# Kernel optimization log

Measured on AMD Instinct MI355X. Metric: run time of the kernel, lower is better.

The kernel has to match this reference:

```python
import jax, jax.numpy as jnp
from jax import lax
import numpy as np

D_MODEL = 2048
BATCH = 8
SEQ = 2048
DEPTH = 4

GRID_W = 64
CTX_LEN = 256
EPS = 1e-6

CONV_W = 4
CONV_LEFT = 2

LRU_WIDTH = D_MODEL // 2
LRU_BLOCKS = 16
LRU_BLOCK = LRU_WIDTH // LRU_BLOCKS
LRU_C = 8.0

HEAD_DIM = 128
ATT_HEADS = D_MODEL // 256
ATT_KV_HEADS = 2
ATT_GROUP = ATT_HEADS // ATT_KV_HEADS
ATT_WIDTH = ATT_HEADS * HEAD_DIM
KV_WIDTH = ATT_KV_HEADS * HEAD_DIM
WINDOW = 128
ATT_BLOCK = 128
ROPE_THETA = 10000.0

SSD_WIDTH = D_MODEL // 2
SSD_HEAD_DIM = 64
SSD_HEADS = SSD_WIDTH // SSD_HEAD_DIM
SSD_GROUPS = 2
SSD_HPG = SSD_HEADS // SSD_GROUPS
SSD_STATE = 128
SSD_CHUNK = 128
SSD_BC = SSD_GROUPS * SSD_STATE
SSD_CONV_CH = SSD_WIDTH + 2 * SSD_BC

MIX_WIDTH = LRU_WIDTH + ATT_WIDTH + SSD_WIDTH
IN_SIZES = (LRU_WIDTH, LRU_WIDTH, ATT_WIDTH, KV_WIDTH, KV_WIDTH, ATT_WIDTH, SSD_CONV_CH, SSD_WIDTH, SSD_HEADS)
IN_WIDTH = sum(IN_SIZES)


def rmsnorm(x, w):
    xf = x.astype(jnp.float32)
    y = xf * lax.rsqrt(jnp.mean(xf * xf, axis=-1, keepdims=True) + EPS)
    return (y * w.astype(jnp.float32)).astype(x.dtype)


def modulation(cond, ada_w, ada_b):
    m = jax.nn.silu(cond) @ ada_w + ada_b
    return jnp.split(m, 3, axis=-1)


def split_cols(p):
    idx, acc = [], 0
    for s in IN_SIZES[:-1]:
        acc += s
        idx.append(acc)
    return jnp.split(p, idx, axis=-1)


def dwconv_centred(x, w, b):
    ch = x.shape[-1]
    y = lax.conv_general_dilated(x, w[:, None, :], window_strides=(1,),
                                 padding=[(CONV_LEFT, CONV_W - 1 - CONV_LEFT)],
                                 dimension_numbers=('NWC', 'WIO', 'NWC'),
                                 feature_group_count=ch)
    return y + b


def maybe_flip(t, rev):
    return jnp.flip(t, axis=1) if rev else t


def rope_2d(n_lat):
    rows = n_lat // GRID_W
    row = jnp.repeat(jnp.arange(rows), GRID_W).astype(jnp.float32)
    col = jnp.tile(jnp.arange(GRID_W), rows).astype(jnp.float32)
    n_freq = HEAD_DIM // 4
    inv = ROPE_THETA ** (-jnp.arange(n_freq, dtype=jnp.float32) / n_freq)
    ang = jnp.concatenate([row[:, None] * inv, col[:, None] * inv], axis=-1)
    return jnp.cos(ang), jnp.sin(ang)


def apply_rope(x, cos, sin):
    x1, x2 = jnp.split(x, 2, axis=-1)
    c = cos[None, :, None, :].astype(x.dtype)
    s = sin[None, :, None, :].astype(x.dtype)
    return jnp.concatenate([x1 * c - x2 * s, x1 * s + x2 * c], axis=-1)


def linear_scan(a, b, reverse):
    def combine(l, r):
        al, bl = l
        ar, br = r
        return al * ar, ar * bl + br
    _, h = lax.associative_scan(combine, (a, b), axis=1, reverse=reverse)
    return h


def rglru_scan(xc, w_a, b_a, w_x, b_x, lam, h0, reverse):
    bsz, L, W = xc.shape
    xf = xc.astype(jnp.float32)
    xb = xf.reshape(bsz, L, LRU_BLOCKS, LRU_BLOCK)
    r = jax.nn.sigmoid(jnp.einsum('blhi,hij->blhj', xb, w_a.astype(jnp.float32)).reshape(bsz, L, W) + b_a)
    i = jax.nn.sigmoid(jnp.einsum('blhi,hij->blhj', xb, w_x.astype(jnp.float32)).reshape(bsz, L, W) + b_x)
    log_a = -LRU_C * r * jax.nn.softplus(-lam.astype(jnp.float32))
    a = jnp.exp(log_a)
    b = jnp.sqrt(-jnp.expm1(2.0 * log_a)) * (i * xf)
    first = L - 1 if reverse else 0
    b = b.at[:, first].add(a[:, first] * h0)
    h = linear_scan(a, b, reverse)
    h_last = h[:, 0] if reverse else h[:, -1]
    return h, h_last


def rglru_mixer(xc, xl, conv_w, conv_b, ga_w, ga_b, gx_w, gx_b, lam):
    xc = dwconv_centred(xc, conv_w, conv_b)
    xl = dwconv_centred(xl, conv_w, conv_b)
    bsz = xl.shape[0]
    outs_c, outs_l = [], []
    for d, rev in enumerate((False, True)):
        h0 = jnp.zeros((bsz, LRU_WIDTH), jnp.float32)
        h_c, hc_last = rglru_scan(xc, ga_w[d], ga_b[d], gx_w[d], gx_b[d], lam[d], h0, rev)
        h_l, _ = rglru_scan(xl, ga_w[d], ga_b[d], gx_w[d], gx_b[d], lam[d], hc_last, rev)
        outs_c.append(h_c)
        outs_l.append(h_l)
    return (outs_c[0] + outs_c[1]).astype(xc.dtype), (outs_l[0] + outs_l[1]).astype(xl.dtype)


def window_attention(qc, kc, vc, ql, kl, vl, sink):
    bsz, S = ql.shape[:2]
    C = kc.shape[1]
    nb = S // ATT_BLOCK
    scale = HEAD_DIM ** -0.5
    sink_f = sink.astype(jnp.float32).reshape(ATT_KV_HEADS, ATT_GROUP)
    qb = ql.reshape(bsz, nb, ATT_BLOCK, ATT_KV_HEADS, ATT_GROUP, HEAD_DIM)
    pad = ((0, 0), (ATT_BLOCK, ATT_BLOCK), (0, 0), (0, 0))
    kp = jnp.pad(kl, pad).reshape(bsz, nb + 2, ATT_BLOCK, ATT_KV_HEADS, HEAD_DIM)
    vp = jnp.pad(vl, pad).reshape(bsz, nb + 2, ATT_BLOCK, ATT_KV_HEADS, HEAD_DIM)
    kb = jnp.concatenate([kp[:, :-2], kp[:, 1:-1], kp[:, 2:]], axis=2)
    vb = jnp.concatenate([vp[:, :-2], vp[:, 1:-1], vp[:, 2:]], axis=2)
    s_lat = jnp.einsum('bnqkgd,bnjkd->bnkgqj', qb, kb).astype(jnp.float32) * scale
    s_ctx = jnp.einsum('bnqkgd,bckd->bnkgqc', qb, kc).astype(jnp.float32) * scale
    qpos = jnp.arange(nb)[:, None] * ATT_BLOCK + jnp.arange(ATT_BLOCK)[None]
    kpos = jnp.arange(nb)[:, None] * ATT_BLOCK - ATT_BLOCK + jnp.arange(3 * ATT_BLOCK)[None]
    rel = qpos[:, :, None] - kpos[:, None, :]
    valid = (jnp.abs(rel) <= WINDOW) & (kpos[:, None, :] >= 0) & (kpos[:, None, :] < S)
    s_lat = jnp.where(valid[None, :, None, None], s_lat, -jnp.inf)
    sink_l = jnp.broadcast_to(sink_f[None, None, :, :, None, None], s_lat.shape[:-1] + (1,))
    p = jax.nn.softmax(jnp.concatenate([s_lat, s_ctx, sink_l], axis=-1), axis=-1)
    nk = 3 * ATT_BLOCK
    p_lat = p[..., :nk].astype(vl.dtype)
    p_ctx = p[..., nk:nk + C].astype(vl.dtype)
    o_l = jnp.einsum('bnkgqj,bnjkd->bnqkgd', p_lat, vb) + jnp.einsum('bnkgqc,bckd->bnqkgd', p_ctx, vc)
    o_l = o_l.reshape(bsz, S, ATT_WIDTH)
    qcg = qc.reshape(bsz, C, ATT_KV_HEADS, ATT_GROUP, HEAD_DIM)
    s_cc = jnp.einsum('bqkgd,bckd->bkgqc', qcg, kc).astype(jnp.float32) * scale
    sink_c = jnp.broadcast_to(sink_f[None, :, :, None, None], s_cc.shape[:-1] + (1,))
    pc = jax.nn.softmax(jnp.concatenate([s_cc, sink_c], axis=-1), axis=-1)[..., :C].astype(vc.dtype)
    o_c = jnp.einsum('bkgqc,bckd->bqkgd', pc, vc).reshape(bsz, C, ATT_WIDTH)
    return o_c, o_l


def ssd_chunked(x, dt, A, Bm, Cm, h0):
    bsz, L = x.shape[:2]
    Q = SSD_CHUNK
    nc = L // Q
    G, R = SSD_GROUPS, SSD_HPG
    x = x.astype(jnp.float32).reshape(bsz, nc, Q, G, R, SSD_HEAD_DIM)
    dt = dt.reshape(bsz, nc, Q, G, R)
    Bm = Bm.astype(jnp.float32).reshape(bsz, nc, Q, G, SSD_STATE)
    Cm = Cm.astype(jnp.float32).reshape(bsz, nc, Q, G, SSD_STATE)
    Acs = jnp.cumsum(dt * A.reshape(G, R), axis=2)
    A_last = Acs[:, :, -1]
    seg = Acs[:, :, :, None] - Acs[:, :, None, :]
    tril = jnp.tril(jnp.ones((Q, Q), bool))[:, :, None, None]
    decay = jnp.exp(jnp.where(tril, seg, -jnp.inf))
    CB = jnp.einsum('bcign,bcjgn->bcijg', Cm, Bm)
    Wm = CB[..., None] * decay * dt[:, :, None]
    y_diag = jnp.einsum('bcijgr,bcjgrp->bcigrp', Wm, x)
    w_state = jnp.exp(A_last[:, :, None] - Acs) * dt
    states = jnp.einsum('bcjgn,bcjgrp->bcgrpn', Bm, x * w_state[..., None])
    def step(h, inp):
        dec, st = inp
        return jnp.exp(dec)[..., None, None] * h + st, h
    h_final, h_in = lax.scan(step, h0, (jnp.moveaxis(A_last, 1, 0), jnp.moveaxis(states, 1, 0)))
    h_in = jnp.moveaxis(h_in, 0, 1)
    y_off = jnp.einsum('bcign,bcgrpn->bcigrp', Cm, h_in) * jnp.exp(Acs)[..., None]
    y = (y_diag + y_off).reshape(bsz, L, SSD_HEADS, SSD_HEAD_DIM)
    return y, h_final


def ssd_prep(xbc, conv_w, conv_b):
    xbc = jax.nn.silu(dwconv_centred(xbc, conv_w, conv_b))
    xs, Bm, Cm = jnp.split(xbc, [SSD_WIDTH, SSD_WIDTH + SSD_BC], axis=-1)
    bsz, L = xs.shape[:2]
    return (xs.reshape(bsz, L, SSD_HEADS, SSD_HEAD_DIM),
            Bm.reshape(bsz, L, SSD_GROUPS, SSD_STATE),
            Cm.reshape(bsz, L, SSD_GROUPS, SSD_STATE))


def ssd_mixer(xbc_c, z_c, dt_c, xbc_l, z_l, dt_l, conv_w, conv_b, dt_bias, A_log, D_skip, norm_w):
    xc, Bc, Cc = ssd_prep(xbc_c, conv_w, conv_b)
    xl, Bl, Cl = ssd_prep(xbc_l, conv_w, conv_b)
    bsz = xl.shape[0]
    Df = D_skip.astype(jnp.float32)[:, None]
    y_c = Df * xc.astype(jnp.float32)
    y_l = Df * xl.astype(jnp.float32)
    for d, rev in enumerate((False, True)):
        A = -jnp.exp(A_log[d].astype(jnp.float32))
        dtc = jax.nn.softplus(dt_c.astype(jnp.float32) + dt_bias[d])
        dtl = jax.nn.softplus(dt_l.astype(jnp.float32) + dt_bias[d])
        h0 = jnp.zeros((bsz, SSD_GROUPS, SSD_HPG, SSD_HEAD_DIM, SSD_STATE), jnp.float32)
        yc_d, hc = ssd_chunked(maybe_flip(xc, rev), maybe_flip(dtc, rev), A,
                               maybe_flip(Bc, rev), maybe_flip(Cc, rev), h0)
        yl_d, _ = ssd_chunked(maybe_flip(xl, rev), maybe_flip(dtl, rev), A,
                              maybe_flip(Bl, rev), maybe_flip(Cl, rev), hc)
        y_c = y_c + maybe_flip(yc_d, rev)
        y_l = y_l + maybe_flip(yl_d, rev)
    y_c = y_c.reshape(bsz, -1, SSD_WIDTH).astype(xbc_c.dtype)
    y_l = y_l.reshape(bsz, -1, SSD_WIDTH).astype(xbc_l.dtype)
    return rmsnorm(y_c * jax.nn.silu(z_c), norm_w), rmsnorm(y_l * jax.nn.silu(z_l), norm_w)

# ... rest of the reference not shown
```

## Files before the change

kernel.hip:

```cpp
#include <hip/hip_runtime.h>
#include <hip/hip_cooperative_groups.h>
#include <cstdio>
#include <cstdint>
namespace cg = cooperative_groups;
#define DUP_X1A 0
#define DUP_X1B 0
#define DUP_ATT 0
#define DUP_X3A 0
#define DUP_X3B 0
#define DUP_G1 0
#define DUP_P0 0
#define DUP_NORM 0
#define DUP_SYNC 0
#define DUP_E1 0
#define E1SEL 0
#define DUP_SWEEP 0
#define DUP_STATES 0
#define DUP_FINAL 0
#define AMODE 0
#define FMODE 0
#define DUP_X1Q 0
#define DUP_ATTQ 0
#define DUP_X3Q 0

__device__ __forceinline__ int tidx() { int t = (int)threadIdx.x; asm volatile("" : "+v"(t)); return t; }

namespace pg8 {
#define PG8_LAS __attribute__((address_space(3)))
typedef unsigned short bf16_t;
typedef short bf16x8 __attribute__((ext_vector_type(8)));
typedef float f32x4 __attribute__((ext_vector_type(4)));
typedef unsigned u32x4 __attribute__((ext_vector_type(4)));
constexpr int BM = 256, BK = 64, HALF = 128, HTB = HALF * BK * 2  , STAGE_BYTES = 8 * HTB, NXCD = 8, WGM = 8;

__host__ __device__ __forceinline__ int lds_byte(int r, int c) { const int st = (r >> 4) * 2 + (c >> 5), rr = r & 15, cc = c & 31, ob = rr * 64 + cc * 2; return st * 1024 + (ob ^ (((ob >> 9) & 1) << 5)); }
__host__ __device__ __forceinline__ void stage_rc(int b, int& R, int& C) { const int st = b / 1024, sb = b % 1024, swz = sb ^ (((sb >> 9) & 1) << 5); R = (st >> 1) * 16 + swz / 64; C = (st & 1) * 32 + (swz % 64) / 2; }
__host__ __device__ __forceinline__ int perm32(int rho) { const int n = rho >> 4, i = rho & 15; return 8 * (i >> 2) + 4 * n + (i & 3); }

struct Unit { int pm, pn; };
struct Gemm { const bf16_t* A; const bf16_t* Bt; int M, N, K; };

struct Order {
    int nM, nN, nwg, G, c, skipctx;
    __device__ void init(int nM_, int nN_, int G_, int c_, int skip_) { nM = nM_; nN = nN_; nwg = nM * nN; G = G_; c = c_; skipctx = skip_; }
    __device__ bool next(int i, Unit& u) const {
        const long L = (long)i * G + c; if (L >= nwg) return false;
        int wgid = (int)L; { const int q = nwg / NXCD, r = nwg % NXCD, xcd = wgid % NXCD, off = wgid / NXCD; wgid = (xcd < r ? xcd * (q + 1) : r * (q + 1) + (xcd - r) * q) + off; }
// ... 294 lines not shown
        WS_GW(p)[idx] = f2bf(w[(size_t)((l * 2 + d) * 16 + j) * 4096 + i * 64 + o]);
    }
}

__device__ __forceinline__ const float* xrow_src(const Params& p, int l, int row) {
    const int b = row / TPB, t = row % TPB;
    if (l == 0) return t < 256 ? p.ctx + ((size_t)b * 256 + t) * DM : p.x + ((size_t)b * 2048 + (t - 256)) * DM;
    return WS_XB(p) + (size_t)row * DM;
}
__device__ __forceinline__ void norm_phase(const Params& p, int l, int G) {
    const int lane = tidx() & 63, wave = tidx() >> 6;
    bf16_t* U = WS_U(p);
    for (int row = blockIdx.x * 8 + wave; row < NTOK; row += G * 8) {
        const int b = row / TPB, t = row % TPB;
        const float* src = xrow_src(p, l, row);
        const float* md = WS_MOD(p) + (size_t)(l * 9 + (t < 256 ? 8 : b)) * 6144;
        f32x4 v[8]; float ss = 0.f;
#pragma unroll
        for (int j = 0; j < 8; ++j) { v[j] = *(const f32x4*)(src + 4 * lane + 256 * j); ss += v[j].x * v[j].x + v[j].y * v[j].y + v[j].z * v[j].z + v[j].w * v[j].w; }
        ss = wave_sum(ss);
        const float rstd = rsqrtf(ss * (1.f / 2048.f) + 1e-6f);
#pragma unroll
        for (int j = 0; j < 8; ++j) {
            const int col = 4 * lane + 256 * j;
            const f32x4 nw = *(const f32x4*)(p.norm_w + l * 2048 + col), sh = *(const f32x4*)(md + col), sc = *(const f32x4*)(md + 2048 + col);
            const f32x4 y = v[j] * rstd * nw * (sc + 1.f) + sh;
            u32x2 w; w.x = cvt_pk_bf16(y.x, y.y); w.y = cvt_pk_bf16(y.z, y.w);
            *(u32x2*)(U + (size_t)row * DM + col) = w;
        }
    }
}

struct EpiG1 {
    static constexpr bool PERM = false, AFTER_DRAIN = false;
    bf16_t* P;
    __device__ __forceinline__ void operator()(const f32x4 (&acc)[2][2][4][2], const pg8::Unit& u, int wr, int wc, int fr, int fq) const {
        const int row0 = u.pm * 256 + wr * 64 + fr, col0 = u.pn * 256 + wc * 32 + 4 * fq;
#pragma unroll
        for (int ai = 0; ai < 2; ++ai)
#pragma unroll
            for (int m = 0; m < 4; ++m) { bf16_t* rowp = P + (size_t)(row0 + ai * 128 + m * 16) * LDP + col0;
#pragma unroll
                for (int bj = 0; bj < 2; ++bj)
#pragma unroll
                    for (int n = 0; n < 2; ++n) { const f32x4 v = acc[ai][bj][m][n]; u32x2 w; w.x = cvt_pk_bf16(v.x, v.y); w.y = cvt_pk_bf16(v.z, v.w); *(u32x2*)(rowp + bj * 128 + n * 16) = w; } }
    }
};
struct EpiG2 {
    static constexpr bool PERM = false, AFTER_DRAIN = false;
    Params p; int l;
    __device__ __forceinline__ void operator()(const f32x4 (&acc)[2][2][4][2], const pg8::Unit& u, int wr, int wc, int fr, int fq) const {
        const int row0 = u.pm * 256 + wr * 64 + fr, col0 = u.pn * 256 + wc * 32 + 4 * fq;
#pragma unroll
        for (int ai = 0; ai < 2; ++ai)
#pragma unroll
            for (int m = 0; m < 4; ++m) {
                const int row = row0 + ai * 128 + m * 16, b = row / TPB, t = row % TPB;
                if (l == 3 && t < 256) continue;
                const float* xo = xrow_src(p, l, row);
                float* dst = (l == 3) ? p.out + ((size_t)b * 2048 + (t - 256)) * DM : WS_XB(p) + (size_t)row * DM;
                const float* gt = WS_MOD(p) + (size_t)(l * 9 + (t < 256 ? 8 : b)) * 6144 + 4096;
#pragma unroll
                for (int bj = 0; bj < 2; ++bj)
#pragma unroll
                    for (int n = 0; n < 2; ++n) { const int col = col0 + bj * 128 + n * 16; const f32x4 xv = *(const f32x4*)(xo + col), g = *(const f32x4*)(gt + col); *(f32x4*)(dst + col) = xv + g * acc[ai][bj][m][n]; }
            }
    }
};

__device__ __forceinline__ void qkprep_row(const Params& p, int l, int row, int lane) {
    const int t = row % TPB;
    bf16_t* rp = WS_P(p) + (size_t)row * LDP;
    float cs = 1.f, sn = 0.f;
    if (t >= 256) {
        const int s = t - 256, rr = s >> 6, cc = s & 63, f = lane & 31;
        const float inv = exp2f(-(float)f * (13.287712379549449f / 32.f));
        const float ang = (float)(lane < 32 ? rr : cc) * inv;
        cs = __cosf(ang); sn = __sinf(ang);
    }
#pragma unroll
    for (int slot = 0; slot < 10; ++slot) {
        const int col = slot < 8 ? C_Q + slot * 128 : C_K + (slot - 8) * 128;
        const float* w = slot < 8 ? p.att_q_norm + l * 128 : p.att_k_norm + l * 128;
        const float v1 = bf2f(rp[col + lane]), v2 = bf2f(rp[col + 64 + lane]);
        const float ss = wave_sum(v1 * v1 + v2 * v2);
        const float rstd = rsqrtf(ss * (1.f / 128.f) + 1e-6f);
        const float y1 = v1 * rstd * w[lane], y2 = v2 * rstd * w[64 + lane];
        float o1 = y1 * cs - y2 * sn, o2 = y1 * sn + y2 * cs;
        if (slot < 8) { o1 *= 0.08838834764831845f; o2 *= 0.08838834764831845f; }
        rp[col + lane] = f2bf(o1); rp[col + 64 + lane] = f2bf(o2);
    }
}

template <int D>
__device__ __forceinline__ void lru_sweep_item(const Params& p, int l, int item, unsigned char* shm) {
    const int tid = tidx(), lane = tid & 63, wave = tid >> 6, ch = tid & 63, seg = tid >> 6;
    const int j = item & 15, b = item >> 4;
    bf16_t* sX = (bf16_t*)shm; bf16_t* sW = (bf16_t*)(shm + 18432);
    float* sA = (float*)(shm + 36864); float* sB = (float*)(shm + 69632); float* sSA = (float*)(shm + 102400); float* sSB = (float*)(shm + 104448);
    bf16_t* sOut = (bf16_t*)(shm + 106496);
    const int mi = wave & 3, nj = wave >> 2, cl = nj * 32 + (lane & 31), cgl = j * 64 + cl;
    const float ba = p.lru_ga_b[(l * 2 + D) * 1024 + cgl], bx = p.lru_gx_b[(l * 2 + D) * 1024 + cgl], sp = softplusf(-p.lru_lambda[(l * 2 + D) * 1024 + cgl]);
    lds_barrier();
    {
        u32x4 wr2[2];
#pragma unroll
        for (int k = 0; k < 2; ++k) { const int idx = tid + k * 512; wr2[k] = *(const u32x4*)(WS_GW(p) + (size_t)(l * 16 + j) * 16384 + D * 8192 + idx * 8); }
#pragma unroll
        for (int k = 0; k < 2; ++k) { const int idx = tid + k * 512; *(u32x4*)(sW + (idx >> 3) * 72 + (idx & 7) * 8) = wr2[k]; }
    }
    u32x4 xr[2], lgr[2], hfr[2];
    {
        const size_t tok0 = (size_t)b * TPB + chunk_at(D, 0) * 128;
#pragma unroll
        for (int k = 0; k < 2; ++k) {
            const int idx = tid + k * 512;
            xr[k] = *(const u32x4*)(WS_LXC(p) + (tok0 + (idx >> 3)) * 1024 + j * 64 + (idx & 7) * 8);
            if (D == 1) { lgr[k] = *(const u32x4*)(WS_P(p) + (tok0 + (idx >> 3)) * LDP + C_LG + j * 64 + (idx & 7) * 8); hfr[k] = *(const u32x4*)(WS_MIX(p) + (tok0 + (idx >> 3)) * MIXW + j * 64 + (idx & 7) * 8); }
        }
    }
    float carry = 0.f;
#pragma unroll 1
    for (int pos = 0; pos < NCH; ++pos) {
        const size_t tok0 = (size_t)b * TPB + chunk_at(D, pos) * 128;
#pragma unroll
        for (int k = 0; k < 2; ++k) { const int idx = tid + k * 512; *(u32x4*)(sX + (idx >> 3) * 72 + (idx & 7) * 8) = xr[k]; }
        u32x4 lgc[2], hfc[2];
// ... 15 lines not shown
            mm32<64>(ga, sX + mi * 32 * 72, 72, sW + (nj * 32) * 72, 72, lane);
            mm32<64>(gx, sX + mi * 32 * 72, 72, sW + (64 + nj * 32) * 72, 72, lane);
#pragma unroll
            for (int r = 0; r < 16; ++r) {
                const int tl = mi * 32 + rowmap32(r, lane);
                const float rg = sigmf(ga[r] + ba), ig = sigmf(gx[r] + bx);
                const float a = __expf(-8.f * rg * sp), mult = __builtin_amdgcn_sqrtf(fmaxf(1.f - a * a, 0.f));
                const float xv = bf2f(sX[tl * 72 + cl]);
                sA[tl * 64 + cl] = a; sB[tl * 64 + cl] = mult * ig * xv;
            }
        }
        lds_barrier();
        {
            float A = 1.f, Bc = 0.f;
#pragma unroll
            for (int q = 0; q < 16; ++q) { const int tl = seg * 16 + (D == 0 ? q : 15 - q); const float a = sA[tl * 64 + ch], bb = sB[tl * 64 + ch]; A = a * A; Bc = a * Bc + bb; }
            sSA[seg * 64 + ch] = A; sSB[seg * 64 + ch] = Bc;
        }
        lds_barrier();
        {
            float h = carry, cn = carry;
            const int myord = D == 0 ? seg : 7 - seg;
#pragma unroll
            for (int s = 0; s < 8; ++s) { const int sg = D == 0 ? s : 7 - s; const float a = sSA[sg * 64 + ch], bb = sSB[sg * 64 + ch]; cn = a * cn + bb; if (s < myord) h = cn; }
            carry = cn;
#pragma unroll
            for (int q = 0; q < 16; ++q) { const int tl = seg * 16 + (D == 0 ? q : 15 - q); h = sA[tl * 64 + ch] * h + sB[tl * 64 + ch]; sOut[tl * 72 + ch] = f2bf(h); }
        }
        lds_barrier();
#pragma unroll
        for (int k = 0; k < 2; ++k) {
            const int idx = tid + k * 512, rr = idx >> 3, ck = idx & 7;
            const u32x4 hv = *(const u32x4*)(sOut + rr * 72 + ck * 8);
            bf16_t* dst = WS_MIX(p) + (tok0 + rr) * MIXW + j * 64 + ck * 8;
            if (D == 0) *(u32x4*)dst = hv;
            else {
                const f32x8 a = unpack8(hv), f = unpack8(hfc[k]), g = unpack8(lgc[k]);
                f32x8 o;
#pragma unroll
                for (int e = 0; e < 8; ++e) o[e] = (a[e] + f[e]) * siluf(g[e]);
                *(u32x4*)dst = pack8(o);
            }
        }
    }
}

__device__ __forceinline__ void prep_elem(const Params& p, int l, int G) {
    const int gt = (int)blockIdx.x * 512 + tidx(), NT = G * 512;
    constexpr int NI = NTOK * 192, U = 3;
    for (int base = gt; base < NI; base += NT * U) {
        u32x4 raw[U][4];
#pragma unroll
        for (int u = 0; u < U; ++u) {
            const int idx = base + u * NT;
            if (idx < NI) {
                const int tok = idx / 192, cgi = idx % 192, b = tok / TPB, t = tok % TPB;
                const int lo = t < 256 ? 0 : 256, hi = t < 256 ? 256 : TPB;
                const int col = cgi < 128 ? C_LX + cgi * 8 : C_XBC + 1024 + (cgi - 128) * 8;
                const bf16_t* src = WS_P(p) + (size_t)b * TPB * LDP + col;
#pragma unroll
                for (int k = 0; k < 4; ++k) { const int tt = t - 2 + k; raw[u][k] = (tt >= lo && tt < hi) ? *(const u32x4*)(src + (size_t)tt * LDP) : (u32x4){0u, 0u, 0u, 0u}; }
            }
        }
#pragma unroll
        for (int u = 0; u < U; ++u) {
            const int idx = base + u * NT;
            if (idx < NI) {
// ... 87 lines not shown
        { const PrepTile T = prep_tile_decode(p, it); prep_tile_finish(p, l, T, tid, raw, shm); }
        if (more) {
#pragma unroll
            for (int k = 0; k < 2; ++k)
#pragma unroll
                for (int q = 0; q < 4; ++q) raw[k][q] = nraw[k][q];
        }
    }
}
__device__ __forceinline__ void prep_dt_item(const Params& p, int l, int item) {
    const int tid = tidx();
    const int c = item % NCH, b = item / NCH;
    const int col32 = tid >> 4, h = col32 >> 1, d = col32 & 1, lane16 = tid & 15, seg = d == 0 ? lane16 : 15 - lane16;
    const float A = -__expf(p.ssd_A_log[(l * 2 + d) * 16 + h]), bias = p.ssd_dt_bias[(l * 2 + d) * 16 + h];
    const float* src = WS_DTP(p) + ((size_t)b * TPB + c * 128) * 16 + h;
    float dtv[8], cs[8], run = 0.f;
    float rawv[8];
#pragma unroll
    for (int q = 0; q < 8; ++q) { const int j = seg * 8 + (d == 0 ? q : 7 - q); rawv[q] = src[j * 16]; }
#pragma unroll
    for (int q = 0; q < 8; ++q) { dtv[q] = softplusf(rawv[q] + bias); run += dtv[q] * A; cs[q] = run; }
    float incl = run;
#pragma unroll
    for (int off = 1; off < 16; off <<= 1) { const float v = __shfl_up(incl, off, 16); if (lane16 >= off) incl += v; }
    const float excl = incl - run;
    float* dta = WS_DTA(p) + ((size_t)(b * 18 + c) * 128) * 32 + col32;
    float* acs = WS_ACS(p) + ((size_t)(b * 18 + c) * 128) * 32 + col32;
#pragma unroll
    for (int q = 0; q < 8; ++q) { const int j = seg * 8 + (d == 0 ? q : 7 - q); dta[j * 32] = dtv[q]; acs[j * 32] = cs[q] + excl; }
    if (lane16 == 15) WS_AL(p)[((b * 2 + d) * 18 + c) * 16 + h] = incl;
}
__device__ __forceinline__ void ssd_states_item(const Params& p, int l, int item, unsigned char* shm) {
    const int tid = tidx(), lane = tid & 63, wave = tid >> 6;
    const int g = item & 1, bc = item >> 1, c = bc % NCH, b = bc / NCH;
    bf16_t* sBT = (bf16_t*)shm; bf16_t* sXw = (bf16_t*)(shm + 34816);
    float* sDt = (float*)(shm + 69632); float* sAcs = (float*)(shm + 77824); bf16_t* sO = (bf16_t*)(shm + 86016); float* sWg = (float*)(shm + 120832);
    const bf16_t* xt = WS_SXT(p) + ((size_t)((b * 18 + c) * 16 + g * 8)) * 8192;
    const bf16_t* btp = WS_SBT(p) + ((size_t)((b * 18 + c) * 2 + g)) * 16384;
    lds_barrier();
    {
        const size_t o = ((size_t)(b * 18 + c) * 128 + (tid >> 2)) * 32 + g * 16 + (tid & 3) * 4;
        const f32x4 vdt = *(const f32x4*)(WS_DTA(p) + o), vac = *(const f32x4*)(WS_ACS(p) + o);
        u32x4 bt[4];
#pragma unroll
        for (int k = 0; k < 4; ++k) { const int idx = tid + k * 512; bt[k] = *(const u32x4*)(btp + (idx >> 4) * 128 + (idx & 15) * 8); }
        *(f32x4*)(sDt + (tid >> 2) * 16 + (tid & 3) * 4) = vdt; *(f32x4*)(sAcs + (tid >> 2) * 16 + (tid & 3) * 4) = vac;
#pragma unroll
        for (int k = 0; k < 4; ++k) { const int idx = tid + k * 512; *(u32x4*)(sBT + (idx >> 4) * 136 + (idx & 15) * 8) = bt[k]; }
    }
    u32x4 xr[2];
#pragma unroll
    for (int k = 0; k < 2; ++k) { const int idx = tid + k * 512; xr[k] = *(const u32x4*)(xt + (idx >> 4) * 128 + (idx & 15) * 8); }
    lds_barrier();
#pragma unroll
    for (int k = 0; k < 4; ++k) { const int idx = tid + k * 512, jj = idx >> 4, col = idx & 15; const float al = (col & 1) == 0 ? sAcs[127 * 16 + col] : sAcs[col]; sWg[col * 128 + jj] = __expf(al - sAcs[jj * 16 + col]) * sDt[jj * 16 + col]; }
#pragma unroll 1
    for (int hh = 0; hh < 8; ++hh) {
        const int h = g * 8 + hh;
        u32x4 xn[2] = {xr[0], xr[1]};
        if (hh < 7) {
#pragma unroll
            for (int k = 0; k < 2; ++k) { const int idx = tid + k * 512; xn[k] = *(const u32x4*)(xt + (size_t)(hh + 1) * 8192 + (idx >> 4) * 128 + (idx & 15) * 8); }
        }
        lds_barrier();
#pragma unroll
        for (int k = 0; k < 2; ++k) {
            const int idx = tid + k * 512, pp = idx >> 4, j8 = (idx & 15) * 8;
            const f32x8 xv = unpack8(xr[k]);
#pragma unroll
            for (int d = 0; d < 2; ++d) {
                const f32x4 w0 = *(const f32x4*)(sWg + (hh * 2 + d) * 128 + j8), w1 = *(const f32x4*)(sWg + (hh * 2 + d) * 128 + j8 + 4);
                f32x8 o;
                o[0] = xv[0] * w0.x; o[1] = xv[1] * w0.y; o[2] = xv[2] * w0.z; o[3] = xv[3] * w0.w; o[4] = xv[4] * w1.x; o[5] = xv[5] * w1.y; o[6] = xv[6] * w1.z; o[7] = xv[7] * w1.w;
                *(u32x4*)(sXw + d * 8704 + pp * 136 + j8) = pack8(o);
            }
        }
        lds_barrier();
        const int mi = wave & 1, nj = wave >> 1;
#pragma unroll
        for (int d = 0; d < 2; ++d) {
            f32x16 acc;
#pragma unroll
            for (int r = 0; r < 16; ++r) acc[r] = 0.f;
            mm32<128>(acc, sXw + d * 8704 + mi * 32 * 136, 136, sBT + nj * 32 * 136, 136, lane);
#pragma unroll
            for (int r = 0; r < 16; ++r) sO[d * 8704 + (mi * 32 + rowmap32(r, lane)) * 136 + nj * 32 + (lane & 31)] = f2bf(acc[r]);
        }
        lds_barrier();
#pragma unroll
        for (int d = 0; d < 2; ++d) {
            bf16_t* base = WS_ST(p) + ((size_t)((b * 2 + d) * 18 + c) * 16 + h) * 8192;
#pragma unroll
            for (int k = 0; k < 2; ++k) { const int idx = tid + k * 512; *(u32x4*)(base + idx * 8) = *(const u32x4*)(sO + d * 8704 + (idx >> 4) * 136 + (idx & 15) * 8); }
        }
        xr[0] = xn[0]; xr[1] = xn[1];
    }
}
__device__ __forceinline__ void ssd_recur_item(const Params& p, int item) {
    const int tid = tidx();
    const int d = item & 1, h = (item >> 1) & 15, b = item >> 5;
    u32x4 s0[NCH], s1[NCH]; float ev[NCH];
#pragma unroll
    for (int pos = 0; pos < NCH; ++pos) {
        const int c = chunk_at(d, pos);
        const bf16_t* ptr = WS_ST(p) + ((size_t)((b * 2 + d) * 18 + c) * 16 + h) * 8192 + tid * 16;
        s0[pos] = *(const u32x4*)ptr; s1[pos] = *(const u32x4*)(ptr + 8);
        ev[pos] = WS_AL(p)[((b * 2 + d) * 18 + c) * 16 + h];
    }
    f32x8 h0, h1;
#pragma unroll
    for (int e = 0; e < 8; ++e) { h0[e] = 0.f; h1[e] = 0.f; }
#pragma unroll
    for (int pos = 0; pos < NCH; ++pos) {
        const int c = chunk_at(d, pos);
        bf16_t* ptr = WS_ST(p) + ((size_t)((b * 2 + d) * 18 + c) * 16 + h) * 8192 + tid * 16;
        *(u32x4*)ptr = pack8(h0); *(u32x4*)(ptr + 8) = pack8(h1);
        const float e = __expf(ev[pos]);
        h0 = h0 * e + unpack8(s0[pos]); h1 = h1 * e + unpack8(s1[pos]);
    }
}
template <int MODE>
__device__ __forceinline__ void ssd_final_item(const Params& p, int l, int item, unsigned char* shm) {
    const int tid = tidx(), lane = tid & 63, wave = tid >> 6;
    const int g = item & 1, bc = item >> 1, c = bc % NCH, b = bc / NCH, t0 = c * 128;
    const size_t tok0 = (size_t)b * TPB + t0;
    bf16_t* sC = (bf16_t*)shm; bf16_t* sBW = (bf16_t*)(shm + 34816); bf16_t* sXT = (bf16_t*)(shm + 69632); bf16_t* sH = (bf16_t*)(shm + 87040);
    float* sDt = (float*)(shm + 104448); float* sAcs = (float*)(shm + 112640);
    bf16_t* sY = sBW;
    const bf16_t* xt = WS_SXT(p) + ((size_t)((b * 18 + c) * 16 + g * 8)) * 8192;
    const bf16_t* zt = WS_P(p) + tok0 * LDP + C_Z + g * 512;
    const bf16_t* hin0 = WS_ST(p) + ((size_t)((b * 2 + 0) * 18 + c) * 16 + g * 8) * 8192;
    const bf16_t* hin1 = WS_ST(p) + ((size_t)((b * 2 + 1) * 18 + c) * 16 + g * 8) * 8192;
    lds_barrier();
    u32x4 xr[2], zr[2], h0r[2];
    {
        const size_t o = ((size_t)(b * 18 + c) * 128 + (tid >> 2)) * 32 + g * 16 + (tid & 3) * 4;
        const f32x4 vdt = *(const f32x4*)(WS_DTA(p) + o), vac = *(const f32x4*)(WS_ACS(p) + o);
        u32x4 cr[4], br[4];
#pragma unroll
        for (int k = 0; k < 4; ++k) { const int idx = tid + k * 512; const bf16_t* s = WS_SBC(p) + (tok0 + (idx >> 4)) * 512 + g * 128 + (idx & 15) * 8; br[k] = *(const u32x4*)s; cr[k] = *(const u32x4*)(s + 256); }
#pragma unroll
        for (int k = 0; k < 2; ++k) {
            const int idx = tid + k * 512;
            xr[k] = *(const u32x4*)(xt + (idx >> 4) * 128 + (idx & 15) * 8);
            zr[k] = *(const u32x4*)(zt + (size_t)(idx >> 3) * LDP + (idx & 7) * 8);
            h0r[k] = *(const u32x4*)(hin0 + idx * 8);
        }
        *(f32x4*)(sDt + (tid >> 2) * 16 + (tid & 3) * 4) = vdt; *(f32x4*)(sAcs + (tid >> 2) * 16 + (tid & 3) * 4) = vac;
#pragma unroll
        for (int k = 0; k < 4; ++k) { const int idx = tid + k * 512; *(u32x4*)(sC + (idx >> 4) * 136 + (idx & 15) * 8) = cr[k]; *(u32x4*)(sBW + (idx >> 4) * 136 + (idx & 15) * 8) = br[k]; }
    }
    lds_barrier();
    const int cmi = wave >> 1, cnj0 = (wave & 1) * 2;
    f32x16 cb0, cb1;
#pragma unroll
    for (int r = 0; r < 16; ++r) { cb0[r] = 0.f; cb1[r] = 0.f; }
    mm32<128>(cb0, sC + cmi * 32 * 136, 136, sBW + cnj0 * 32 * 136, 136, lane);
    mm32<128>(cb1, sC + cmi * 32 * 136, 136, sBW + (cnj0 + 1) * 32 * 136, 136, lane);
    const int ymi = wave & 3, ynj = wave >> 2;
#pragma unroll 1
    for (int hh = 0; hh < 8; ++hh) {
        const int h = g * 8 + hh;
        lds_barrier();
#pragma unroll
        for (int k = 0; k < 2; ++k) { const int idx = tid + k * 512; *(u32x4*)(sXT + (idx >> 4) * 136 + (idx & 15) * 8) = xr[k]; *(u32x4*)(sH + (idx >> 4) * 136 + (idx & 15) * 8) = h0r[k]; }
        u32x4 h1r[2];
#pragma unroll
        for (int k = 0; k < 2; ++k) h1r[k] = *(const u32x4*)(hin1 + (size_t)hh * 8192 + (tid + k * 512) * 8);
        f32x16 yacc;
#pragma unroll
        for (int r = 0; r < 16; ++r) yacc[r] = 0.f;
#pragma unroll 1
        for (int d = 0; d < 2; ++d) {
            const int col = hh * 2 + d;
            if (d == 1) {
                lds_barrier();
#pragma unroll
                for (int k = 0; k < 2; ++k) { const int idx = tid + k * 512; *(u32x4*)(sH + (idx >> 4) * 136 + (idx & 15) * 8) = h1r[k]; }
            }
            if (MODE < 2) {
                float aci[16];
#pragma unroll
                for (int r = 0; r < 16; ++r) aci[r] = sAcs[(cmi * 32 + rowmap32(r, lane)) * 16 + col];
#pragma unroll
                for (int tt = 0; tt < 2; ++tt) {
                    const int jg = (cnj0 + tt) * 32 + (lane & 31);
                    const float acj = sAcs[jg * 16 + col], dtj = sDt[jg * 16 + col];
                    const int dj0 = jg - cmi * 32 - 4 * (lane >> 5), dj = d == 0 ? dj0 : -dj0;
#pragma unroll
                    for (int r = 0; r < 16; ++r) {
                        const int ro = (r & 3) + 8 * (r >> 2);
                        const int sd = d == 0 ? dj - ro : dj + ro;
                        float arg = aci[r] - acj; arg = sd <= 0 ? arg : -INFINITY;
                        const float cbv = tt == 0 ? cb0[r] : cb1[r];
                        sBW[(cmi * 32 + rowmap32(r, lane)) * 136 + jg] = f2bf(cbv * __expf(arg) * dtj);
                    }
                }
            }
            lds_barrier();
            f32x16 ad, ao;
#pragma unroll
            for (int r = 0; r < 16; ++r) { ad[r] = 0.f; ao[r] = 0.f; }
            if (MODE < 3) { mm32<128>(ad, sBW + ymi * 32 * 136, 136, sXT + ynj * 32 * 136, 136, lane);
            mm32<128>(ao, sC + ymi * 32 * 136, 136, sH + ynj * 32 * 136, 136, lane); }
#pragma unroll
            for (int r = 0; r < 16; ++r) { const int ig = ymi * 32 + rowmap32(r, lane); yacc[r] += ad[r] + __expf(sAcs[ig * 16 + col]) * ao[r]; }
            if (d == 0 && hh < 7) {
#pragma unroll
                for (int k = 0; k < 2; ++k) {
                    const int idx = tid + k * 512;
                    xr[k] = *(const u32x4*)(xt + (size_t)(hh + 1) * 8192 + (idx >> 4) * 128 + (idx & 15) * 8);
                    h0r[k] = *(const u32x4*)(hin0 + (size_t)(hh + 1) * 8192 + idx * 8);
                }
            }
        }
        const float Dh = p.ssd_D[l * 16 + h];
        const int pl = ynj * 32 + (lane & 31);
#pragma unroll
        for (int r = 0; r < 16; ++r) { const int ig = ymi * 32 + rowmap32(r, lane); yacc[r] += Dh * bf2f(sXT[pl * 136 + ig]); }
        lds_barrier();
#pragma unroll
        for (int r = 0; r < 16; ++r) { const int ig = ymi * 32 + rowmap32(r, lane); sY[ig * 72 + pl] = f2bf(yacc[r]); }
        lds_barrier();
#pragma unroll
        for (int k = 0; k < 2; ++k) {
            const int idx = tid + k * 512, rr = idx >> 3, pk = idx & 7;
            const f32x8 yv = unpack8(*(const u32x4*)(sY + rr * 72 + pk * 8)), zv = unpack8(zr[k]);
            f32x8 o;
#pragma unroll
            for (int e = 0; e < 8; ++e) o[e] = yv[e] * siluf(zv[e]);
            if (MODE < 1) *(u32x4*)(WS_MIX(p) + (tok0 + rr) * MIXW + 2048 + h * 64 + pk * 8) = pack8(o); else asm volatile("" :: "v"(o[0]), "v"(o[7]));
        }
        if (hh < 7) {
#pragma unroll
            for (int k = 0; k < 2; ++k) { const int idx = tid + k * 512; zr[k] = *(const u32x4*)(zt + (size_t)(idx >> 3) * LDP + (hh + 1) * 64 + (idx & 7) * 8); }
        }
    }
}
__device__ __forceinline__ void ssd_norm_phase(const Params& p, int l, int G) {
    const int lane = tidx() & 63, wave = tidx() >> 6;
    for (int row = blockIdx.x * 8 + wave; row < NTOK; row += G * 8) {
        bf16_t* rp = WS_MIX(p) + (size_t)row * MIXW + 2048;
        f32x8 v0 = unpack8(*(const u32x4*)(rp + lane * 8)), v1 = unpack8(*(const u32x4*)(rp + 512 + lane * 8));
        float ss = 0.f;
#pragma unroll
        for (int e = 0; e < 8; ++e) ss += v0[e] * v0[e] + v1[e] * v1[e];
        ss = wave_sum(ss);
        const float rstd = rsqrtf(ss * (1.f / 1024.f) + 1e-6f);
        const float* nw = p.ssd_norm_w + l * 1024;
#pragma unroll
        for (int e = 0; e < 8; ++e) { v0[e] = v0[e] * rstd * nw[lane * 8 + e]; v1[e] = v1[e] * rstd * nw[512 + lane * 8 + e]; }
        *(u32x4*)(rp + lane * 8) = pack8(v0); *(u32x4*)(rp + 512 + lane * 8) = pack8(v1);
    }
}

template <int MODE>
__device__ __forceinline__ void attn_item(const Params& p, int l, int item, unsigned char* shm) {
    const int tid = tidx(), lane = tid & 63, wave = tid >> 6, fr = lane & 15, fq = lane >> 4;
    const int hp = item & 3, bq = item >> 2, qblk = bq % NCH, b = bq / NCH, kh = hp >> 1;
    const bf16_t* P = WS_P(p);
    bf16_t* sK = (bf16_t*)shm; bf16_t* sVT = (bf16_t*)(shm + 34816); bf16_t* sPw = (bf16_t*)(shm + 69632) + wave * (2 * 16 * 136);
    const size_t tokq0 = (size_t)b * TPB + qblk * 128;
    bf16x8 aq[2][4];
#pragma unroll
    for (int hd = 0; hd < 2; ++hd)
#pragma unroll
// ... 203 lines not shown
    __syncthreads();
    unsigned* qctr = (unsigned*)(p.ws + OFF_BAR) + 3584;
    const XcdBarrier xb = xcd_barrier_post((unsigned*)(p.ws + OFF_BAR), (volatile LAS unsigned*)(shm + LDS_CTL));
    for (int rep = 0; rep < 1 + DUP_P0; ++rep) phase0(p, shm, G);
    grid.sync();
#pragma unroll 1
    for (int l = 0; l < 4; ++l) {
        for (int rep = 0; rep < 1 + DUP_NORM; ++rep) norm_phase(p, l, G);
        xcd_barrier(xb);
        {
            pg8::Gemm g{WS_U(p), WS_WTIN(p) + (size_t)l * 7424 * 2048, NTOK, 7168, 2048};
            pg8::Order S; S.init(72, 28, G, bid, 0);
            EpiG1 E{WS_P(p)};
            for (int rep = 0; rep < 1 + DUP_G1; ++rep) pg8::gemm_phase<EpiG1, pg8::Order>((PG8_LAS unsigned char*)shm, g, S, E);
            {
                const int tq = tidx(), wave = tq >> 6, lane = tq & 63, fr = lane & 15, fq = lane >> 4;
                for (int wu = bid * 8 + wave; wu < NTOK / 16; wu += G * 8) {
                    const bf16_t* ap = WS_U(p) + (size_t)(wu * 16 + fr) * 2048 + 8 * fq;
                    const bf16_t* bp = WS_WTIN(p) + ((size_t)l * 7424 + 7168 + fr) * 2048 + 8 * fq;
                    f32x4 acc = (f32x4){0.f, 0.f, 0.f, 0.f};
#pragma unroll 8
                    for (int kk = 0; kk < 64; ++kk) { const bf16x8 a = *(const bf16x8*)(ap + kk * 32), bq = *(const bf16x8*)(bp + kk * 32); acc = __builtin_amdgcn_mfma_f32_16x16x32_bf16(a, bq, acc, 0, 0, 0); }
#pragma unroll
                    for (int r = 0; r < 4; ++r) WS_DTP(p)[(size_t)(wu * 16 + fq * 4 + r) * 16 + fr] = acc[r];
                }
            }
        }
        for (int rep = 0; rep < 1 + DUP_SYNC; ++rep) xcd_barrier(xb);
        for (int rep = 0; rep < 1 + DUP_E1; ++rep) {
            if (rep == 0 || E1SEL == 0 || E1SEL == 1) for (int it = bid; it < 144; it += G) prep_dt_item(p, l, it);
            if (rep == 0 || E1SEL == 0 || E1SEL == 2) { __syncthreads(); prep_tiles(p, l, bid, G, shm); }
            if (rep == 0 || E1SEL == 0 || E1SEL == 3) prep_elem(p, l, G);
        }
        { const int tq = tidx(), wave = tq >> 6, lane = tq & 63; for (int row = bid * 8 + wave; row < NTOK; row += G * 8) qkprep_row(p, l, row, lane); }
        xcd_barrier(xb);
        QUEUE_LOOP(qctr + (l * 3 + 0) * 64, 128 + 288, { if (it < 128) lru_sweep_item<0>(p, l, it, shm); else ssd_states_item(p, l, it - 128, shm); });
#if DUP_SWEEP
        __syncthreads(); for (int it = bid; it < 128; it += G) lru_sweep_item<0>(p, l, it, shm);
#endif
#if DUP_STATES
        __syncthreads(); for (int it = bid; it < 256; it += G) ssd_states_item(p, l, it, shm);
#endif
        xcd_barrier(xb);
        QUEUE_LOOP(qctr + (l * 3 + 1) * 64, 256 + 576, { if (it < 256) ssd_recur_item(p, it); else attn_item<0>(p, l, it - 256, shm); });
#if DUP_ATTQ
        __syncthreads(); QUEUE_LOOP(qctr + (12 + l * 3 + 1) * 64, 576, { attn_item<AMODE>(p, l, it, shm); });
#endif
        xcd_barrier(xb);
        QUEUE_LOOP(qctr + (l * 3 + 2) * 64, 128 + 288, { if (it < 128) lru_sweep_item<1>(p, l, it, shm); else ssd_final_item<0>(p, l, it - 128, shm); });
#if DUP_FINAL
        __syncthreads(); for (int it = bid; it < 256; it += G) ssd_final_item<FMODE>(p, l, it, shm);
#endif
        xcd_barrier(xb);
#ifndef SK_X4
        ssd_norm_phase(p, l, G);
#endif
        xcd_barrier(xb);
        {
            pg8::Gemm g{WS_MIX(p), WS_WTOUT(p) + (size_t)l * 2048 * 3072, NTOK, 2048, 3072};
            pg8::Order S; S.init(l == 3 ? 64 : 72, 8, G, bid, l == 3 ? 1 : 0);
            EpiG2 E{p, l};
#ifndef SK_G2
            pg8::gemm_phase<EpiG2, pg8::Order>((PG8_LAS unsigned char*)shm, g, S, E);
#endif
        }
        if (l < 3) xcd_barrier(xb);
    }
}

extern "C" void kernel_launch(void* const* d_in, const int* in_sizes, int n_in, void* d_out, int out_size, void* d_ws, size_t ws_size, hipStream_t stream) {
    static int grid = 0;
    if (grid == 0) {
        if (n_in != 25 || ws_size < WS_END) { fprintf(stderr, "kernel_launch: need 25 inputs and %zu bytes of workspace (got %d, %zu)\n", (size_t)WS_END, n_in, ws_size); grid = -1; return; }
        int dev = 0, cus = 0, per_cu = 0;
        hipGetDevice(&dev);
        hipDeviceGetAttribute(&cus, hipDeviceAttributeMultiprocessorCount, dev);
        if (hipFuncSetAttribute((const void*)mega, hipFuncAttributeMaxDynamicSharedMemorySize, LDS_BYTES) != hipSuccess) { fprintf(stderr, "kernel_launch: hipFuncSetAttribute failed\n"); grid = -1; return; }
        if (hipOccupancyMaxActiveBlocksPerMultiprocessor(&per_cu, (const void*)mega, 512, LDS_BYTES) != hipSuccess || per_cu < 1) { fprintf(stderr, "kernel_launch: occupancy query gave %d\n", per_cu); per_cu = 1; }
        (void)hipGetLastError();
        grid = cus * 1;
        if (grid <= 0) grid = 256;
    }
    if (grid < 0) return;
    Params p{};
    const float** pf = (const float**)&p;
    for (int i = 0; i < 25; ++i) pf[i] = (const float*)d_in[i];
    p.out = (float*)d_out; p.ws = (unsigned char*)d_ws;
    if (hipMemsetAsync((char*)d_ws + OFF_BAR, 0, 32768, stream) != hipSuccess) { fprintf(stderr, "kernel_launch: memset of barrier words failed\n"); return; }
    void* args[] = {&p};
    hipError_t e = hipLaunchCooperativeKernel((const void*)mega, dim3(grid), dim3(512), args, LDS_BYTES, stream);
    if (e != hipSuccess) fprintf(stderr, "cooperative launch failed: %s (grid %d)\n", hipGetErrorString(e), grid);
}
```

Before: 6.096 ms.

## Split SSD state/final items by half head-group and widen G1 epilogue stores

SSD states and final work items now each cover four heads instead of eight, which doubles the item count (288 to 576) in the two shared work queues. The goal is better load balance against the LRU sweep items, at the cost of reloading the per-chunk B/C/dt setup twice. The G1 epilogue switches to the permuted accumulator layout so each lane packs 8 bf16 values into one 128-bit store instead of two 64-bit stores. Disabled DUP_* probe hooks for the sweep, G2 and qk-prep phases are also added.

```diff
diff --git a/kernel.hip b/kernel.hip
--- a/kernel.hip
+++ b/kernel.hip
@@ -13,6 +13,9 @@
 #define DUP_NORM 0
 #define DUP_SYNC 0
 #define DUP_E1 0
+#define DUP_SWEEP1 0
+#define DUP_G2 0
+#define DUP_QK 0
 #define E1SEL 0
 #define DUP_SWEEP 0
 #define DUP_STATES 0
@@ -373,23 +376,23 @@
 }
 
 struct EpiG1 {
-    static constexpr bool PERM = false, AFTER_DRAIN = false;
+    static constexpr bool PERM = true, AFTER_DRAIN = false;
     bf16_t* P;
     __device__ __forceinline__ void operator()(const f32x4 (&acc)[2][2][4][2], const pg8::Unit& u, int wr, int wc, int fr, int fq) const {
-        const int row0 = u.pm * 256 + wr * 64 + fr, col0 = u.pn * 256 + wc * 32 + 4 * fq;
+        const int row0 = u.pm * 256 + wr * 64 + fr, col0 = u.pn * 256 + wc * 32 + 8 * fq;
 #pragma unroll
         for (int ai = 0; ai < 2; ++ai)
 #pragma unroll
             for (int m = 0; m < 4; ++m) { bf16_t* rowp = P + (size_t)(row0 + ai * 128 + m * 16) * LDP + col0;
 #pragma unroll
-                for (int bj = 0; bj < 2; ++bj)
-#pragma unroll
-                    for (int n = 0; n < 2; ++n) { const f32x4 v = acc[ai][bj][m][n]; u32x2 w; w.x = cvt_pk_bf16(v.x, v.y); w.y = cvt_pk_bf16(v.z, v.w); *(u32x2*)(rowp + bj * 128 + n * 16) = w; } }
+                for (int bj = 0; bj < 2; ++bj) { const f32x4 v0 = acc[ai][bj][m][0], v1 = acc[ai][bj][m][1];
+                    u32x4 w; w.x = cvt_pk_bf16(v0.x, v0.y); w.y = cvt_pk_bf16(v0.z, v0.w); w.z = cvt_pk_bf16(v1.x, v1.y); w.w = cvt_pk_bf16(v1.z, v1.w);
+                    *(u32x4*)(rowp + bj * 128) = w; } }
     }
 };
 struct EpiG2 {
     static constexpr bool PERM = false, AFTER_DRAIN = false;
-    Params p; int l;
+    Params p; int l; int scr;
     __device__ __forceinline__ void operator()(const f32x4 (&acc)[2][2][4][2], const pg8::Unit& u, int wr, int wc, int fr, int fq) const {
         const int row0 = u.pm * 256 + wr * 64 + fr, col0 = u.pn * 256 + wc * 32 + 4 * fq;
 #pragma unroll
@@ -399,7 +402,7 @@
                 const int row = row0 + ai * 128 + m * 16, b = row / TPB, t = row % TPB;
                 if (l == 3 && t < 256) continue;
                 const float* xo = xrow_src(p, l, row);
-                float* dst = (l == 3) ? p.out + ((size_t)b * 2048 + (t - 256)) * DM : WS_XB(p) + (size_t)row * DM;
+                float* dst = scr ? (float*)WS_P(p) + (size_t)row * DM : (l == 3) ? p.out + ((size_t)b * 2048 + (t - 256)) * DM : WS_XB(p) + (size_t)row * DM;
                 const float* gt = WS_MOD(p) + (size_t)(l * 9 + (t < 256 ? 8 : b)) * 6144 + 4096;
 #pragma unroll
                 for (int bj = 0; bj < 2; ++bj)
@@ -409,6 +412,7 @@
     }
 };
 
+template <int SCR>
 __device__ __forceinline__ void qkprep_row(const Params& p, int l, int row, int lane) {
     const int t = row % TPB;
     bf16_t* rp = WS_P(p) + (size_t)row * LDP;
@@ -429,11 +433,11 @@
         const float y1 = v1 * rstd * w[lane], y2 = v2 * rstd * w[64 + lane];
         float o1 = y1 * cs - y2 * sn, o2 = y1 * sn + y2 * cs;
         if (slot < 8) { o1 *= 0.08838834764831845f; o2 *= 0.08838834764831845f; }
-        rp[col + lane] = f2bf(o1); rp[col + 64 + lane] = f2bf(o2);
-    }
-}
-
-template <int D>
+        if (SCR) { bf16_t* sp = WS_ST(p) + (size_t)row * 1280 + slot * 128; sp[lane] = f2bf(o1); sp[64 + lane] = f2bf(o2); } else { rp[col + lane] = f2bf(o1); rp[col + 64 + lane] = f2bf(o2); }
+    }
+}
+
+template <int D, int SCR = 0>
 __device__ __forceinline__ void lru_sweep_item(const Params& p, int l, int item, unsigned char* shm) {
     const int tid = tidx(), lane = tid & 63, wave = tid >> 6, ch = tid & 63, seg = tid >> 6;
     const int j = item & 15, b = item >> 4;
@@ -515,7 +519,7 @@
         for (int k = 0; k < 2; ++k) {
             const int idx = tid + k * 512, rr = idx >> 3, ck = idx & 7;
             const u32x4 hv = *(const u32x4*)(sOut + rr * 72 + ck * 8);
-            bf16_t* dst = WS_MIX(p) + (tok0 + rr) * MIXW + j * 64 + ck * 8;
+            bf16_t* dst = SCR ? WS_P(p) + (tok0 + rr) * LDP + j * 64 + ck * 8 : WS_MIX(p) + (tok0 + rr) * MIXW + j * 64 + ck * 8;
             if (D == 0) *(u32x4*)dst = hv;
             else {
                 const f32x8 a = unpack8(hv), f = unpack8(hfc[k]), g = unpack8(lgc[k]);
@@ -669,7 +673,7 @@
 }
 __device__ __forceinline__ void ssd_states_item(const Params& p, int l, int item, unsigned char* shm) {
     const int tid = tidx(), lane = tid & 63, wave = tid >> 6;
-    const int g = item & 1, bc = item >> 1, c = bc % NCH, b = bc / NCH;
+    const int g = item & 1, hh0 = ((item >> 1) & 1) * 4, bc = item >> 2, c = bc % NCH, b = bc / NCH;
     bf16_t* sBT = (bf16_t*)shm; bf16_t* sXw = (bf16_t*)(shm + 34816);
     float* sDt = (float*)(shm + 69632); float* sAcs = (float*)(shm + 77824); bf16_t* sO = (bf16_t*)(shm + 86016); float* sWg = (float*)(shm + 120832);
     const bf16_t* xt = WS_SXT(p) + ((size_t)((b * 18 + c) * 16 + g * 8)) * 8192;
@@ -687,15 +691,15 @@
     }
     u32x4 xr[2];
 #pragma unroll
-    for (int k = 0; k < 2; ++k) { const int idx = tid + k * 512; xr[k] = *(const u32x4*)(xt + (idx >> 4) * 128 + (idx & 15) * 8); }
+    for (int k = 0; k < 2; ++k) { const int idx = tid + k * 512; xr[k] = *(const u32x4*)(xt + (size_t)hh0 * 8192 + (idx >> 4) * 128 + (idx & 15) * 8); }
     lds_barrier();
 #pragma unroll
     for (int k = 0; k < 4; ++k) { const int idx = tid + k * 512, jj = idx >> 4, col = idx & 15; const float al = (col & 1) == 0 ? sAcs[127 * 16 + col] : sAcs[col]; sWg[col * 128 + jj] = __expf(al - sAcs[jj * 16 + col]) * sDt[jj * 16 + col]; }
 #pragma unroll 1
-    for (int hh = 0; hh < 8; ++hh) {
+    for (int hh = hh0; hh < hh0 + 4; ++hh) {
         const int h = g * 8 + hh;
         u32x4 xn[2] = {xr[0], xr[1]};
-        if (hh < 7) {
+        if (hh < hh0 + 3) {
 #pragma unroll
             for (int k = 0; k < 2; ++k) { const int idx = tid + k * 512; xn[k] = *(const u32x4*)(xt + (size_t)(hh + 1) * 8192 + (idx >> 4) * 128 + (idx & 15) * 8); }
         }
@@ -759,7 +763,7 @@
 template <int MODE>
 __device__ __forceinline__ void ssd_final_item(const Params& p, int l, int item, unsigned char* shm) {
     const int tid = tidx(), lane = tid & 63, wave = tid >> 6;
-    const int g = item & 1, bc = item >> 1, c = bc % NCH, b = bc / NCH, t0 = c * 128;
+    const int g = item & 1, hh0 = ((item >> 1) & 1) * 4, bc = item >> 2, c = bc % NCH, b = bc / NCH, t0 = c * 128;
     const size_t tok0 = (size_t)b * TPB + t0;
     bf16_t* sC = (bf16_t*)shm; bf16_t* sBW = (bf16_t*)(shm + 34816); bf16_t* sXT = (bf16_t*)(shm + 69632); bf16_t* sH = (bf16_t*)(shm + 87040);
     float* sDt = (float*)(shm + 104448); float* sAcs = (float*)(shm + 112640);
@@ -779,9 +783,9 @@
 #pragma unroll
         for (int k = 0; k < 2; ++k) {
             const int idx = tid + k * 512;
-            xr[k] = *(const u32x4*)(xt + (idx >> 4) * 128 + (idx & 15) * 8);
-            zr[k] = *(const u32x4*)(zt + (size_t)(idx >> 3) * LDP + (idx & 7) * 8);
-            h0r[k] = *(const u32x4*)(hin0 + idx * 8);
+            xr[k] = *(const u32x4*)(xt + (size_t)hh0 * 8192 + (idx >> 4) * 128 + (idx & 15) * 8);
+            zr[k] = *(const u32x4*)(zt + (size_t)(idx >> 3) * LDP + hh0 * 64 + (idx & 7) * 8);
+            h0r[k] = *(const u32x4*)(hin0 + (size_t)hh0 * 8192 + idx * 8);
         }
         *(f32x4*)(sDt + (tid >> 2) * 16 + (tid & 3) * 4) = vdt; *(f32x4*)(sAcs + (tid >> 2) * 16 + (tid & 3) * 4) = vac;
 #pragma unroll
@@ -796,7 +800,7 @@
     mm32<128>(cb1, sC + cmi * 32 * 136, 136, sBW + (cnj0 + 1) * 32 * 136, 136, lane);
     const int ymi = wave & 3, ynj = wave >> 2;
 #pragma unroll 1
-    for (int hh = 0; hh < 8; ++hh) {
+    for (int hh = hh0; hh < hh0 + 4; ++hh) {
         const int h = g * 8 + hh;
         lds_barrier();
 #pragma unroll
@@ -842,7 +846,7 @@
             mm32<128>(ao, sC + ymi * 32 * 136, 136, sH + ynj * 32 * 136, 136, lane); }
 #pragma unroll
             for (int r = 0; r < 16; ++r) { const int ig = ymi * 32 + rowmap32(r, lane); yacc[r] += ad[r] + __expf(sAcs[ig * 16 + col]) * ao[r]; }
-            if (d == 0 && hh < 7) {
+            if (d == 0 && hh < hh0 + 3) {
 #pragma unroll
                 for (int k = 0; k < 2; ++k) {
                     const int idx = tid + k * 512;
@@ -868,7 +872,7 @@
             for (int e = 0; e < 8; ++e) o[e] = yv[e] * siluf(zv[e]);
             if (MODE < 1) *(u32x4*)(WS_MIX(p) + (tok0 + rr) * MIXW + 2048 + h * 64 + pk * 8) = pack8(o); else asm volatile("" :: "v"(o[0]), "v"(o[7]));
         }
-        if (hh < 7) {
+        if (hh < hh0 + 3) {
 #pragma unroll
             for (int k = 0; k < 2; ++k) { const int idx = tid + k * 512; zr[k] = *(const u32x4*)(zt + (size_t)(idx >> 3) * LDP + (hh + 1) * 64 + (idx & 7) * 8); }
         }
@@ -1138,9 +1142,16 @@
             if (rep == 0 || E1SEL == 0 || E1SEL == 2) { __syncthreads(); prep_tiles(p, l, bid, G, shm); }
             if (rep == 0 || E1SEL == 0 || E1SEL == 3) prep_elem(p, l, G);
         }
-        { const int tq = tidx(), wave = tq >> 6, lane = tq & 63; for (int row = bid * 8 + wave; row < NTOK; row += G * 8) qkprep_row(p, l, row, lane); }
+        { const int tq = tidx(), wave = tq >> 6, lane = tq & 63; for (int row = bid * 8 + wave; row < NTOK; row += G * 8) qkprep_row<0>(p, l, row, lane);
+#if DUP_QK
+          for (int row = bid * 8 + wave; row < NTOK; row += G * 8) qkprep_row<1>(p, l, row, lane);
+#endif
+        }
         xcd_barrier(xb);
-        QUEUE_LOOP(qctr + (l * 3 + 0) * 64, 128 + 288, { if (it < 128) lru_sweep_item<0>(p, l, it, shm); else ssd_states_item(p, l, it - 128, shm); });
+        QUEUE_LOOP(qctr + (l * 3 + 0) * 64, 128 + 576, { if (it < 128) lru_sweep_item<0>(p, l, it, shm); else ssd_states_item(p, l, it - 128, shm); });
+#if DUP_X1Q
+        __syncthreads(); QUEUE_LOOP(qctr + (12 + l * 3 + 0) * 64, 128 + 576, { if (it < 128) lru_sweep_item<0>(p, l, it, shm); else ssd_states_item(p, l, it - 128, shm); });
+#endif
 #if DUP_SWEEP
         __syncthreads(); for (int it = bid; it < 128; it += G) lru_sweep_item<0>(p, l, it, shm);
 #endif
@@ -1153,9 +1164,12 @@
         __syncthreads(); QUEUE_LOOP(qctr + (12 + l * 3 + 1) * 64, 576, { attn_item<AMODE>(p, l, it, shm); });
 #endif
         xcd_barrier(xb);
-        QUEUE_LOOP(qctr + (l * 3 + 2) * 64, 128 + 288, { if (it < 128) lru_sweep_item<1>(p, l, it, shm); else ssd_final_item<0>(p, l, it - 128, shm); });
+        QUEUE_LOOP(qctr + (l * 3 + 2) * 64, 128 + 576, { if (it < 128) lru_sweep_item<1>(p, l, it, shm); else ssd_final_item<0>(p, l, it - 128, shm); });
 #if DUP_FINAL
         __syncthreads(); for (int it = bid; it < 256; it += G) ssd_final_item<FMODE>(p, l, it, shm);
+#endif
+#if DUP_SWEEP1
+        __syncthreads(); for (int it = bid; it < 128; it += G) lru_sweep_item<1, 1>(p, l, it, shm);
 #endif
         xcd_barrier(xb);
 #ifndef SK_X4
@@ -1165,7 +1179,10 @@
         {
             pg8::Gemm g{WS_MIX(p), WS_WTOUT(p) + (size_t)l * 2048 * 3072, NTOK, 2048, 3072};
             pg8::Order S; S.init(l == 3 ? 64 : 72, 8, G, bid, l == 3 ? 1 : 0);
-            EpiG2 E{p, l};
+            EpiG2 E{p, l, 0};
+#if DUP_G2
+            { EpiG2 E2{p, l, 1}; pg8::gemm_phase<EpiG2, pg8::Order>((PG8_LAS unsigned char*)shm, g, S, E2); }
+#endif
 #ifndef SK_G2
             pg8::gemm_phase<EpiG2, pg8::Order>((PG8_LAS unsigned char*)shm, g, S, E);
 #endif
```

Result: faster. 5.926 ms (-2.8%).
